# Kernel optimization log

Measured on AMD Instinct MI355X. Metric: run time of the kernel, lower is better.

The kernel has to match this reference:

```python
import jax, jax.numpy as jnp
from jax import lax
import numpy as np

D_MODEL = 1024
BATCH = 1
SEQ = 16384
DEPTH = 2
DEC_BATCH = 32
DEC_SEQ = 1
PAST_LEN = 16384

PLE_DIM = 256
D_FF = 2816
RMS_EPS = 1e-6
NEG_BIG = -1e30
MIN_F = 1e-30
A_HEADS = 8
A_HEAD_DIM = 64
A_CONFIGS = ((128, 1), (512, 4), (2048, 16))
A_MAX_WINDOW = 2048
B_HEADS = 4
B_KEY_DIM = 128
B_VAL_DIM = 64
C_HEADS = 4
C_KEY_DIM = 32
C_VAL_DIM = 64
C_GATE_RANK = 16
C_GATE_TEMP = 16.0
CHUNK = 64

A_WIDTH = A_HEADS * A_HEAD_DIM
B_WIDTH = B_HEADS * B_VAL_DIM
C_WIDTH = C_HEADS * C_VAL_DIM
D_MIX = A_WIDTH + B_WIDTH + C_WIDTH
PROJ_SIZES = (A_WIDTH, A_WIDTH, A_WIDTH,
              B_HEADS * B_KEY_DIM, B_HEADS * B_KEY_DIM, B_WIDTH, B_WIDTH,
              C_HEADS * C_KEY_DIM, C_HEADS * C_KEY_DIM, C_WIDTH, C_GATE_RANK, C_WIDTH)
PROJ_WIDTH = sum(PROJ_SIZES)


def rms_norm(x, g):
    xf = x.astype(jnp.float32)
    y = xf * lax.rsqrt(jnp.mean(xf * xf, axis=-1, keepdims=True) + RMS_EPS)
    return (y * g.astype(jnp.float32)).astype(x.dtype)


def swiglu(x, wg, wu, wd):
    return (jax.nn.silu(x @ wg) * (x @ wu)) @ wd


def alibi_slopes():
    return 2.0 ** (-8.0 * jnp.arange(1, A_HEADS + 1, dtype=jnp.float32) / A_HEADS)


def split_projection(z):
    cuts = [int(c) for c in np.cumsum(PROJ_SIZES)[:-1]]
    return jnp.split(z, cuts, axis=-1)


def dilated_attn_prompt(q, k, v, window, dil, slopes):
    b, t, h, e = q.shape
    sub = window // dil
    blk = sub
    span = dil * blk
    t_pad = -(-t // span) * span
    pad = ((0, 0), (0, t_pad - t), (0, 0), (0, 0))
    q, k, v = jnp.pad(q, pad), jnp.pad(k, pad), jnp.pad(v, pad)
    nb = t_pad // span
    shp = (b, nb, blk, dil, h, e)
    qb, kb, vb = q.reshape(shp), k.reshape(shp), v.reshape(shp)

    def with_prev(a):
        prev = jnp.pad(a, ((0, 0), (1, 0), (0, 0), (0, 0), (0, 0), (0, 0)))[:, :-1]
        return jnp.concatenate([prev, a], axis=2)

    kk, vv = with_prev(kb), with_prev(vb)
    s = jnp.einsum('bnqrhe,bnkrhe->bnrhqk', qb, kk).astype(jnp.float32)
    qi = jnp.arange(blk)[:, None]
    ki = jnp.arange(2 * blk)[None, :]
    j = qi + blk - ki
    band = (j >= 0) & (j <= sub)
    key_sub = jnp.arange(nb)[:, None, None] * blk + ki[None] - blk
    valid = band[None] & (key_sub >= 0)
    bias = -slopes[:, None, None] * (j * dil).astype(jnp.float32)[None]
    s = jnp.where(valid[None, :, None, None], s + bias, NEG_BIG)
    mx = jnp.max(s, axis=-1, keepdims=True)
    p = jnp.exp(s - mx)
    den = jnp.sum(p, axis=-1, keepdims=True)
    o = jnp.einsum('bnrhqk,bnkrhe->bnqrhe', p / den, vv.astype(jnp.float32))
    lse = (mx + jnp.log(den))[..., 0]
    o = o.reshape(b, t_pad, h, e)[:, :t]
    lse = jnp.transpose(lse, (0, 1, 4, 2, 3)).reshape(b, t_pad, h)[:, :t]
    return o, lse


def dilated_attn_sample(q, k_all, v_all, n_past, window, dil, slopes):
    s_len = q.shape[1]
    sub = window // dil
    jj = jnp.arange(sub + 1)
    idx = n_past + jnp.arange(s_len)[:, None] - jj[None] * dil
    valid = idx >= 0
    idx = jnp.maximum(idx, 0)
    kg = k_all[:, idx]
    vg = v_all[:, idx]
    sc = jnp.einsum('bqhe,bqjhe->bqhj', q, kg).astype(jnp.float32)
    sc = sc - slopes[:, None] * (jj * dil).astype(jnp.float32)[None]
    sc = jnp.where(valid[None, :, None, :], sc, NEG_BIG)
    mx = jnp.max(sc, axis=-1, keepdims=True)
    p = jnp.exp(sc - mx)
    den = jnp.sum(p, axis=-1, keepdims=True)
    o = jnp.einsum('bqhj,bqjhe->bqhe', p / den, vg.astype(jnp.float32))
    lse = (mx + jnp.log(den))[..., 0]
    return o, lse


def merge_by_denominator(outs, lses):
    w = jax.nn.softmax(jnp.stack(lses, axis=0), axis=0)
    return jnp.einsum('cbth,cbthe->bthe', w, jnp.stack(outs, axis=0))


def gated_linear_recurrence(q, k, v, log_f, s0):
    b, t, h, dk = q.shape
    dv = v.shape[-1]
    c = min(CHUNK, t)
    t_pad = -(-t // c) * c
    nc = t_pad // c

    def chunks(a):
        a = jnp.pad(a.astype(jnp.float32), ((0, 0), (0, t_pad - t), (0, 0), (0, 0)))
        return jnp.moveaxis(a.reshape(b, nc, c, h, a.shape[-1]), 1, 0)

    causal = jnp.tril(jnp.ones((c, c), dtype=bool))

    def step(state, inp):
        qc, kc, vc, gc = inp
        g_cum = jnp.cumsum(gc, axis=1)
        diff = g_cum[:, :, None] - g_cum[:, None, :]
        decay = jnp.exp(jnp.where(causal[None, :, :, None, None], diff, NEG_BIG))
        att = jnp.einsum('bthk,btshk->bths', qc, decay * kc[:, None])
        o = (jnp.einsum('bths,bshv->bthv', att, vc)
             + jnp.einsum('bthk,bhkv->bthv', qc * jnp.exp(g_cum), state))
        g_last = g_cum[:, -1]
        new_state = (jnp.exp(g_last)[..., None] * state
                     + jnp.einsum('bshk,bshv->bhkv', kc * jnp.exp(g_last[:, None] - g_cum), vc))
        return new_state, o

    s_fin, o = lax.scan(step, s0.astype(jnp.float32),
                        (chunks(q), chunks(k), chunks(v), chunks(log_f)))
    o = jnp.moveaxis(o, 0, 1).reshape(b, t_pad, h, dv)[:, :t]
    return o.astype(v.dtype), s_fin


def mixing(hn, w_in, lb, b_norm, c_w_gate, c_gate_bias, c_norm, w_out, k_past, v_past, b_state0, c_state0):
    bsz, t, _ = hn.shape
    aq, ak, av, bq, bf, bi, bg, cq, ck, cv, clr, cg = split_projection(hn @ w_in)

    def heads(a, n):
        return a.reshape(bsz, t, n, -1)

    aq = heads(aq, A_HEADS) * (A_HEAD_DIM ** -0.5)
    ak = heads(ak, A_HEADS)
    av = heads(av, A_HEADS)
    slopes = alibi_slopes()
    if k_past is None:
        res = [dilated_attn_prompt(aq, ak, av, w, d, slopes) for (w, d) in A_CONFIGS]
    else:
        k_all = jnp.concatenate([k_past.astype(ak.dtype), ak], axis=1)
        v_all = jnp.concatenate([v_past.astype(av.dtype), av], axis=1)
        n_past = k_past.shape[1]
        res = [dilated_attn_sample(aq, k_all, v_all, n_past, w, d, slopes) for (w, d) in A_CONFIGS]
    o_a = merge_by_denominator([r[0] for r in res], [r[1] for r in res])
    o_a = o_a.reshape(bsz, t, A_WIDTH).astype(hn.dtype)

    z = heads(bf, B_HEADS).astype(jnp.float32)
    f_b = lb + (1.0 - lb) * jax.nn.sigmoid(z)
    log_f = jnp.log(jnp.maximum(f_b, MIN_F))
    k_b = 1.0 - f_b
    q_b = jax.nn.silu(heads(bq, B_HEADS))
    i_b = heads(bi, B_HEADS)
    o_b, s_b = gated_linear_recurrence(q_b, k_b, i_b, log_f, b_state0)
    o_b = rms_norm(o_b, b_norm.reshape(B_HEADS, B_VAL_DIM)) * jax.nn.sigmoid(heads(bg, B_HEADS))

    q_c = heads(cq, C_HEADS) * (C_KEY_DIM ** -0.5)
    k_c = heads(ck, C_HEADS)
    v_c = heads(cv, C_HEADS)
    g_c = jax.nn.log_sigmoid((clr @ c_w_gate + c_gate_bias).astype(jnp.float32)) / C_GATE_TEMP
    o_c, s_c = gated_linear_recurrence(q_c, k_c, v_c, heads(g_c, C_HEADS), c_state0)
    o_c = rms_norm(o_c, c_norm.reshape(C_HEADS, C_VAL_DIM)) * jax.nn.silu(heads(cg, C_HEADS))

    mixed = jnp.concatenate([o_a, o_b.reshape(bsz, t, B_WIDTH), o_c.reshape(bsz, t, C_WIDTH)], axis=-1)
    return mixed @ w_out, ak, av, s_b, s_c


def run_trunk(x, p, prm, lb_all, k_cache, v_cache, s_b_in, s_c_in):
    bsz, t, _ = x.shape
    h = x
    k_rows, v_rows, sb_out, sc_out = [], [], [], []
    for i in range(DEPTH):
        h = h + 0.5 * swiglu(rms_norm(h, prm['ffn1_norm'][i]), prm['ffn1_w_gate'][i],
                             prm['ffn1_w_up'][i], prm['ffn1_w_down'][i])
        if k_cache is None:
            k_past, v_past = None, None
            sb0 = jnp.zeros((bsz, B_HEADS, B_KEY_DIM, B_VAL_DIM), jnp.float32)
            sc0 = jnp.zeros((bsz, C_HEADS, C_KEY_DIM, C_VAL_DIM), jnp.float32)
        else:
            k_past, v_past, sb0, sc0 = k_cache[i], v_cache[i], s_b_in[i], s_c_in[i]
        mixed, ak, av, sb, sc = mixing(rms_norm(h, prm['mix_norm'][i]), prm['w_in'][i], lb_all[i],
                                       prm['b_out_norm'][i], prm['c_w_gate'][i], prm['c_gate_bias'][i],
                                       prm['c_out_norm'][i], prm['w_out'][i], k_past, v_past, sb0, sc0)
        h = h + mixed
        h = h + 0.5 * swiglu(rms_norm(h, prm['ffn2_norm'][i]), prm['ffn2_w_gate'][i],
                             prm['ffn2_w_up'][i], prm['ffn2_w_down'][i])
        hn = rms_norm(h, prm['ple_norm'][i])
        h = h + jax.nn.sigmoid(hn @ prm['ple_w_gate'][i]) * (p[i].astype(h.dtype) @ prm['ple_w_proj'][i])
        if k_cache is None:
            keep = min(A_MAX_WINDOW, t)
            ak, av = ak[:, t - keep:], av[:, t - keep:]
        k_rows.append(ak)
        v_rows.append(av)
        sb_out.append(sb)
        sc_out.append(sc)
    y = rms_norm(h, prm['final_norm'])
    return y, jnp.stack(k_rows), jnp.stack(v_rows), jnp.stack(sb_out), jnp.stack(sc_out)


def setup_inputs(seed: int = 0) -> dict:
    key = jax.random.key(seed)
    keys = list(jax.random.split(key, 40))

    def nrm(shape, scale):
        return scale * jax.random.normal(keys.pop(), shape, jnp.float32)

    n_buf = min(A_MAX_WINDOW, PAST_LEN)
    L = DEPTH
    return {
        'x_prompt': nrm((BATCH, SEQ, D_MODEL), 1.0),
        'x_sample': nrm((DEC_BATCH, DEC_SEQ, D_MODEL), 1.0),
        'cache_k_a': nrm((L, DEC_BATCH, n_buf, A_HEADS, A_HEAD_DIM), 1.0),
        'cache_v_a': nrm((L, DEC_BATCH, n_buf, A_HEADS, A_HEAD_DIM), 1.0),
        'state_b': nrm((L, DEC_BATCH, B_HEADS, B_KEY_DIM, B_VAL_DIM), 0.5),
        'state_c': nrm((L, DEC_BATCH, C_HEADS, C_KEY_DIM, C_VAL_DIM), 0.5),
        'p_prompt': nrm((L, BATCH, SEQ, PLE_DIM), 1.0),
        'p_sample': nrm((L, DEC_BATCH, DEC_SEQ, PLE_DIM), 1.0),
        'ffn1_norm': 1.0 + nrm((L, D_MODEL), 0.02),
        'ffn1_w_gate': nrm((L, D_MODEL, D_FF), D_MODEL ** -0.5),
        'ffn1_w_up': nrm((L, D_MODEL, D_FF), D_MODEL ** -0.5),
        'ffn1_w_down': nrm((L, D_FF, D_MODEL), D_FF ** -0.5),
        'mix_norm': 1.0 + nrm((L, D_MODEL), 0.02),
        'w_in': nrm((L, D_MODEL, PROJ_WIDTH), D_MODEL ** -0.5),
        'lb_logits': nrm((L, B_HEADS, B_KEY_DIM), 1.0),
        'b_out_norm': 1.0 + nrm((L, B_WIDTH), 0.02),
        'c_w_gate': nrm((L, C_GATE_RANK, C_HEADS * C_KEY_DIM), C_GATE_RANK ** -0.5),
        'c_gate_bias': nrm((L, C_HEADS * C_KEY_DIM), 0.1),
        'c_out_norm': 1.0 + nrm((L, C_WIDTH), 0.02),
        'w_out': nrm((L, D_MIX, D_MODEL), D_MIX ** -0.5),
# ... rest of the reference not shown
```

## Files before the change

kernel.hip:

```cpp
#include <hip/hip_runtime.h>
#include <hip/hip_cooperative_groups.h>
#include <cstdio>
#include <cstdint>
namespace cg = cooperative_groups;
namespace pg8 {
#define PG8_LAS __attribute__((address_space(3)))
typedef unsigned short bf16_t;
typedef short bf16x8 __attribute__((ext_vector_type(8)));
typedef float f32x4 __attribute__((ext_vector_type(4)));
typedef unsigned u32x4 __attribute__((ext_vector_type(4)));
constexpr int BM = 256, BK = 64, HALF = 128, HTB = HALF * BK * 2  , STAGE_BYTES = 8 * HTB, NXCD = 8, WGM = 8;

__host__ __device__ __forceinline__ int lds_byte(int r, int c) { const int st = (r >> 4) * 2 + (c >> 5), rr = r & 15, cc = c & 31, ob = rr * 64 + cc * 2; return st * 1024 + (ob ^ (((ob >> 9) & 1) << 5)); }
__host__ __device__ __forceinline__ void stage_rc(int b, int& R, int& C) { const int st = b / 1024, sb = b % 1024, swz = sb ^ (((sb >> 9) & 1) << 5); R = (st >> 1) * 16 + swz / 64; C = (st & 1) * 32 + (swz % 64) / 2; }
__host__ __device__ __forceinline__ int perm32(int rho) { const int n = rho >> 4, i = rho & 15; return 8 * (i >> 2) + 4 * n + (i & 3); }

struct Unit { int pm, pn; };
struct Gemm { const bf16_t* A; const bf16_t* Bt; int M, N, K; };

struct StaticOrder {
    int nM, nN, nwg, G, c;
    __host__ __device__ void init(int M, int N, int G_, int c_) { nM = M / BM; nN = N / BM; nwg = nM * nN; G = G_; c = c_; }
    __host__ __device__ bool next(int i, Unit& u) const {
        const long L = (long)i * G + c; if (L >= nwg) return false;
// ... 304 lines not shown
            PG8_BAR; PG8_WAIT_L(0); PG8_MMA(0, 1, At, B1); PG8_BAR;
            PG8_LDA(At, 1, 1); PG8_STAGE(PG8_SA(1, 0), a3, voffA);
            PG8_BAR; PG8_WAIT_L(0); PG8_MMA(1, 0, At, B0); PG8_BAR; PG8_SCHED;
            PG8_STAGE(PG8_SB(1, 1), b3 + hstep, voffB);
            PG8_WAIT_V(6); PG8_BAR; PG8_MMA(1, 1, At, B1); PG8_BAR;
            }
        }
        if constexpr (ALIGN_EPI) { if (wr == 0) PG8_BAR; }
        if constexpr (!Epi::AFTER_DRAIN) { E(acc, cur, wr, wc, fr, fq); S.done(cur); }
        if (!has_next) break;
#pragma unroll
        for (int a = 0; a < 2; ++a)
#pragma unroll
            for (int b = 0; b < 2; ++b)
#pragma unroll
                for (int m = 0; m < 4; ++m)
#pragma unroll
                    for (int n = 0; n < 2; ++n) acc[a][b][m][n] = (f32x4){0.f, 0.f, 0.f, 0.f};
        cur = nxt; cA = nA; cB = nB; ++ui;
        if constexpr (ALIGN_EPI) { if (wr == 1) PG8_BAR; }
    }
    PG8_WAIT_V(0);
    if constexpr (!ALIGN_EPI) { if (wr == 0) PG8_BAR; }
    PG8_BAR;
    if constexpr (Epi::AFTER_DRAIN) { E.fused(acc, cur, wr, wc, fr, fq, lds, wid, lane); S.done(cur); }
#undef PG8_SA
#undef PG8_SB
#undef PG8_STAGE
#undef PG8_LDA
#undef PG8_LDB
#undef PG8_MMA
#undef PG8_WAIT_V
#undef PG8_WAIT_L
#undef PG8_BAR
#undef PG8_SCHED
}
}

using pg8::bf16_t; using pg8::bf16x8; using pg8::f32x4; using pg8::u32x4; using pg8::f32x16; using pg8::cvt_pk_bf16; using pg8::fsigmoid; using pg8::fsilu; using pg8::RMS_EPS;
typedef float f32x2 __attribute__((ext_vector_type(2)));
typedef unsigned u32x2 __attribute__((ext_vector_type(2)));
constexpr int T = 16384, DM = 1024, FF = 2816, PW = 3856, NPAD = 4096, NS = 32, NCH = 256  , NCHB = 128  ;
constexpr int NTHR = 512, NWAVES = 8;
constexpr int LDS_BYTES = 147456;

constexpr size_t O_YP = 0, O_YS = 16777216, O_KAP = O_YS + 32768, O_VAP = O_KAP + 2097152, O_SBP = O_VAP + 2097152, O_SCP = O_SBP + 65536,
                 O_KAS = O_SCP + 16384, O_VAS = O_KAS + 32768, O_SBS = O_VAS + 32768, O_SCS = O_SBS + 2097152, O_END = O_SCS + 524288;
constexpr size_t al256(size_t x) { return (x + 255) & ~(size_t)255; }
constexpr size_t SZ_W1GU = (size_t)5632 * 1024 * 2, SZ_W1D = (size_t)1024 * 2816 * 2, SZ_WIN = (size_t)4096 * 1024 * 2, SZ_WOUT = (size_t)1024 * 1024 * 2, SZ_WPG = SZ_WOUT, SZ_WPP = (size_t)1024 * 256 * 2;
constexpr size_t WL_W1GU = 0, WL_W1D = WL_W1GU + SZ_W1GU, WL_WIN = WL_W1D + SZ_W1D, WL_WOUT = WL_WIN + SZ_WIN, WL_W2GU = WL_WOUT + SZ_WOUT, WL_W2D = WL_W2GU + SZ_W1GU,
                 WL_WPG = WL_W2D + SZ_W1D, WL_WPP = WL_WPG + SZ_WPG, WL_SIZE = WL_WPP + SZ_WPP;
constexpr size_t WS_W = 0;
constexpr size_t WS_HB0 = al256(WS_W + 2 * WL_SIZE), WS_HB1 = WS_HB0 + (size_t)T * DM * 2;
constexpr size_t WS_ACT = WS_HB1 + (size_t)T * DM * 2;
constexpr size_t WS_QB = WS_ACT + (size_t)T * FF * 2, WS_KB = WS_QB + (size_t)T * 512 * 2, WS_VB = WS_KB + (size_t)T * 512 * 2;
constexpr size_t WS_ZF = WS_VB + (size_t)T * 512 * 2;
constexpr size_t WS_OC = WS_ZF + (size_t)T * 2560 * 4, WS_LSE = WS_OC + (size_t)3 * T * 512 * 2;
constexpr size_t WS_MIX = WS_LSE + (size_t)3 * T * 8 * 4;
constexpr size_t WS_PB = WS_MIX + (size_t)T * DM * 2;
constexpr size_t WS_UB = WS_PB + (size_t)2 * T * 256 * 2, WS_UC = WS_UB + (size_t)NCH * 32768 * 4, WS_AB = WS_UC + (size_t)NCH * 8192 * 4, WS_AC = WS_AB + (size_t)NCH * 512 * 4;
constexpr size_t WS_SSQ0 = WS_AC + (size_t)NCH * 128 * 4, WS_SSQ1 = WS_SSQ0 + (size_t)T * 16 * 4;
constexpr size_t WS_PP = WS_SSQ1 + (size_t)T * 16 * 4;
constexpr size_t WS_LB = WS_PP + (size_t)T * DM * 4;
constexpr size_t WS_HSB0 = WS_LB + 4096, WS_HSB1 = WS_HSB0 + (size_t)NS * DM * 2, WS_ACTS = WS_HSB1 + (size_t)NS * DM * 2, WS_ZS = WS_ACTS + al256((size_t)NS * FF * 2),
                 WS_MIXS = WS_ZS + (size_t)NS * NPAD * 4, WS_PSB = WS_MIXS + (size_t)NS * DM * 2, WS_SSQS0 = WS_PSB + (size_t)2 * NS * 256 * 2, WS_SSQS1 = WS_SSQS0 + (size_t)NS * 32 * 4,
                 WS_BAR = al256(WS_SSQS1 + (size_t)NS * 32 * 4), WS_BAR_BYTES = 16384, WS_FCB = WS_BAR + WS_BAR_BYTES, WS_END = WS_FCB + (size_t)T * 128 * 4;

struct Args { const float* in[28]; float* out; unsigned char* ws; };

#define LWAIT() asm volatile("s_waitcnt lgkmcnt(0)" ::: "memory")
__device__ __forceinline__ float wave_sum(float v) {
#pragma unroll
    for (int o = 1; o < 64; o <<= 1) v += __shfl_xor(v, o);
    return v;
}
__device__ __forceinline__ unsigned pk2(float lo, float hi) { return cvt_pk_bf16(lo, hi); }

__device__ __forceinline__ int map_row(int kind, int n) {
    if (kind == 1) return 256 * (n >> 7) + (n & 127);
    if (kind == 2) return 256 * (n >> 7) + (n & 127) + 128;
    if (kind == 3) return n < 3584 ? n : (n < 3600 ? 3840 + (n - 3584) : 3584 + (n - 3600));
    return n;
}
struct TrDesc { const float* W; const float* gain; bf16_t* WT; int K, N, kind, item; };
__device__ __forceinline__ void tr_load(const TrDesc& d, float (&wv)[32], int lane) {
    const int nblk = (d.N + 31) / 32, kb = d.item / nblk, nb = d.item % nblk, k0 = 64 * kb, n0 = 32 * nb;
    const int n = n0 + (lane & 31); const bool ok = n < d.N;
    const float* wp = d.W + (size_t)(k0 + (lane >> 5)) * d.N + (ok ? n : 0);
#pragma unroll
    for (int i = 0; i < 32; ++i) wv[i] = wp[(size_t)(2 * i) * d.N];
}
__device__ __forceinline__ void tr_to_lds(const TrDesc& d, const float (&wv)[32], float* scr, int lane) {
    const int nblk = (d.N + 31) / 32, nb = d.item % nblk, n0 = 32 * nb;
    const bool ok = n0 + (lane & 31) < d.N;
#pragma unroll
    for (int i = 0; i < 32; ++i) scr[(2 * i + (lane >> 5)) * 33 + (lane & 31)] = ok ? wv[i] : 0.f;
}
__device__ __forceinline__ void tr_readout(const TrDesc& d, const float* scr, int lane) {
    const int nblk = (d.N + 31) / 32, kb = d.item / nblk, nb = d.item % nblk, k0 = 64 * kb, n0 = 32 * nb;
    const int c = lane & 7;
    f32x4 g0 = (f32x4){1.f, 1.f, 1.f, 1.f}, g1 = g0;
    if (d.gain) { g0 = *(const f32x4*)(d.gain + k0 + 8 * c); g1 = *(const f32x4*)(d.gain + k0 + 8 * c + 4); }
#pragma unroll
    for (int j = 0; j < 4; ++j) {
        const int nl = (lane >> 3) + 8 * j, n = n0 + nl;
        const float* s = scr + (8 * c) * 33 + nl;
        u32x4 o; o.x = pk2(s[0 * 33] * g0[0], s[1 * 33] * g0[1]); o.y = pk2(s[2 * 33] * g0[2], s[3 * 33] * g0[3]); o.z = pk2(s[4 * 33] * g1[0], s[5 * 33] * g1[1]); o.w = pk2(s[6 * 33] * g1[2], s[7 * 33] * g1[3]);
        if (n < d.N) *(u32x4*)(d.WT + (size_t)map_row(d.kind, n) * d.K + k0 + 8 * c) = o;
    }
}

__device__ __forceinline__ void sgemm_tile(const bf16_t* A, const bf16_t* Bt, int K, int n0, float* part, int wave, int lane) {
    const int c32 = lane & 31, hi = lane >> 5, nch = K >> 6;
    f32x16 acc;
#pragma unroll
    for (int i = 0; i < 16; ++i) acc[i] = 0.f;
    for (int ch0 = wave; ch0 < nch; ch0 += 3 * NWAVES) {
        bf16x8 a[3][4], b[3][4];
#pragma unroll
        for (int c = 0; c < 3; ++c) { const int ch = ch0 + c * NWAVES;
            if (ch < nch) { const bf16_t* ap = A + (size_t)c32 * K + ch * 64 + hi * 32; const bf16_t* bp = Bt + (size_t)(n0 + c32) * K + ch * 64 + hi * 32;
#pragma unroll
                for (int j = 0; j < 4; ++j) { a[c][j] = *(const bf16x8*)(ap + 8 * j); b[c][j] = *(const bf16x8*)(bp + 8 * j); } } }
#pragma unroll
        for (int c = 0; c < 3; ++c) { const int ch = ch0 + c * NWAVES;
            if (ch < nch) {
#pragma unroll
                for (int j = 0; j < 4; ++j) acc = __builtin_amdgcn_mfma_f32_32x32x16_bf16(a[c][j], b[c][j], acc, 0, 0, 0); } }
    }
#pragma unroll
    for (int rr = 0; rr < 16; ++rr) { const int row = (rr & 3) + 8 * (rr >> 2) + 4 * hi; part[(wave * 32 + row) * 33 + c32] = acc[rr]; }
}
__device__ __forceinline__ float part_sum(const float* part, int row, int col) {
    float s = 0.f;
#pragma unroll
    for (int w = 0; w < NWAVES; ++w) s += part[(w * 32 + row) * 33 + col];
    return s;
}
__device__ __forceinline__ float row_rinv32(const float* ssqs, int row) {
    const f32x4* p = (const f32x4*)(ssqs + row * 32); float s = 0.f;
#pragma unroll
    for (int i = 0; i < 8; ++i) { const f32x4 a = p[i]; s += (a[0] + a[1]) + (a[2] + a[3]); }
    return rsqrtf(s * (1.0f / 1024.0f) + RMS_EPS);
}
constexpr int PART_FLOATS = 8 * 32 * 33;

#define ATT_LOAD_QK(UNIT) do { const int cfg_ = (UNIT) >> 12, rem_ = (UNIT) & 4095, h_ = rem_ >> 9, blk_ = rem_ & 511, dsh_ = cfg_ * 2, r_ = blk_ & ((1 << dsh_) - 1), i0_ = (blk_ >> dsh_) * 32; \
        const int tq_ = ((i0_ + c32) << dsh_) + r_; \
        _Pragma("unroll") for (int s = 0; s < 4; ++s) qf[s] = *(const bf16x8*)(Qb + (size_t)tq_ * 512 + h_ * 64 + 16 * s + 8 * hi); \
        _Pragma("unroll") for (int kt = 0; kt < 2; ++kt) { int ik = i0_ - 128 + 32 * kt + c32; ik = ik < 0 ? 0 : ik; \
            const bf16_t* kp = Kb + (size_t)((ik << dsh_) + r_) * 512 + h_ * 64 + 8 * hi; \
            _Pragma("unroll") for (int s = 0; s < 4; ++s) kf[kt][s] = *(const bf16x8*)(kp + 16 * s); } } while (0)
__device__ __forceinline__ void attn_units(unsigned char* wsb, int unit0, int nu, unsigned char* vt, int lane) {
    const bf16_t* Qb = (const bf16_t*)(wsb + WS_QB); const bf16_t* Kb = (const bf16_t*)(wsb + WS_KB); const bf16_t* Vb = (const bf16_t*)(wsb + WS_VB);
    bf16_t* Oc = (bf16_t*)(wsb + WS_OC); float* LSE = (float*)(wsb + WS_LSE);
    const int c32 = lane & 31, hi = lane >> 5;
    bf16x8 qf[4], kf[5][4];
    if (nu > 0) ATT_LOAD_QK(unit0);
    for (int ui = 0; ui < nu; ++ui) {
        const int unit = unit0 + ui;
        const int cfg = unit >> 12, rem = unit & 4095, h = rem >> 9, blk = rem & 511;
        const int dsh = cfg * 2, dil = 1 << dsh;
        const int r = blk & (dil - 1), ib = blk >> dsh, i0 = ib * 32;
        const float sl2 = exp2f(-(float)(h + 1)) * (float)dil * 1.4426950408889634f;
        const int tq = ((i0 + c32) << dsh) + r;
        float brr[16];
#pragma unroll
        for (int rr = 0; rr < 16; ++rr) brr[rr] = sl2 * (float)((rr & 3) + 8 * (rr >> 2) + 4 * hi);
#pragma unroll
        for (int kt = 2; kt < 5; ++kt) { int ik = i0 - 128 + 32 * kt + c32; ik = ik < 0 ? 0 : ik;
            const bf16_t* kp = Kb + (size_t)((ik << dsh) + r) * 512 + h * 64 + 8 * hi;
#pragma unroll
            for (int s = 0; s < 4; ++s) kf[kt][s] = *(const bf16x8*)(kp + 16 * s); }
        f32x16 st[5];
#pragma unroll
        for (int kt = 0; kt < 5; ++kt) {
            const float base = -sl2 * (float)(128 + c32 - 32 * kt);
            f32x16 a;
#pragma unroll
            for (int i = 0; i < 16; ++i) a[i] = base + brr[i];
#pragma unroll
            for (int s = 0; s < 4; ++s) a = __builtin_amdgcn_mfma_f32_32x32x16_bf16(kf[kt][s], qf[s], a, 0, 0, 0);
            st[kt] = a;
        }
        u32x4 vreg[3][4];
#pragma unroll
        for (int kt = 0; kt < 3; ++kt)
#pragma unroll
            for (int cc = 0; cc < 4; ++cc) {
                const int chunk = lane + 64 * cc, key = chunk >> 3, part = chunk & 7;
                int ik = i0 - 128 + 32 * kt + key; ik = ik < 0 ? 0 : ik;
                vreg[kt][cc] = *(const u32x4*)(Vb + (size_t)((ik << dsh) + r) * 512 + h * 64 + part * 8);
            }
#pragma unroll
        for (int rr = 0; rr < 16; ++rr) {
            const int kk = (rr & 3) + 8 * (rr >> 2) + 4 * hi;
            st[0][rr] = (kk >= c32) ? st[0][rr] : -1e30f;
            st[4][rr] = (kk <= c32) ? st[4][rr] : -1e30f;
        }
        if (i0 < 128) {
#pragma unroll
            for (int kt = 0; kt < 4; ++kt)
#pragma unroll
                for (int rr = 0; rr < 16; ++rr) { const int kk = (rr & 3) + 8 * (rr >> 2) + 4 * hi; st[kt][rr] = (i0 - 128 + 32 * kt + kk >= 0) ? st[kt][rr] : -1e30f; }
        }
        float mx = -1e30f;
#pragma unroll
        for (int kt = 0; kt < 5; ++kt)
#pragma unroll
            for (int rr = 0; rr < 16; ++rr) mx = fmaxf(mx, st[kt][rr]);
        mx = fmaxf(mx, __shfl_xor(mx, 32));
        float den = 0.f;
        bf16x8 pf[5][2];
#pragma unroll
        for (int kt = 0; kt < 5; ++kt)
#pragma unroll
            for (int s2 = 0; s2 < 2; ++s2) {
                float p[8];
#pragma unroll
                for (int j = 0; j < 8; ++j) { p[j] = __builtin_amdgcn_exp2f(st[kt][8 * s2 + j] - mx); den += p[j]; }
                u32x4 w; w.x = cvt_pk_bf16(p[0], p[1]); w.y = cvt_pk_bf16(p[2], p[3]); w.z = cvt_pk_bf16(p[4], p[5]); w.w = cvt_pk_bf16(p[6], p[7]);
                pf[kt][s2] = __builtin_bit_cast(bf16x8, w);
            }
        den += __shfl_xor(den, 32);
        if (ui + 1 < nu) ATT_LOAD_QK(unit + 1);
        f32x16 o0, o1;
#pragma unroll
        for (int i = 0; i < 16; ++i) { o0[i] = 0.f; o1[i] = 0.f; }
#pragma unroll
        for (int kt = 0; kt < 5; ++kt) {
#pragma unroll
            for (int cc = 0; cc < 4; ++cc) {
                const int chunk = lane + 64 * cc, key = chunk >> 3, part = chunk & 7;
                *(u32x4*)(vt + key * 144 + part * 16) = vreg[kt % 3][cc];
            }
            if (kt < 2) {
#pragma unroll
                for (int cc = 0; cc < 4; ++cc) {
                    const int chunk = lane + 64 * cc, key = chunk >> 3, part = chunk & 7;
                    int ik = i0 - 128 + 32 * (kt + 3) + key; ik = ik < 0 ? 0 : ik;
                    vreg[kt][cc] = *(const u32x4*)(Vb + (size_t)((ik << dsh) + r) * 512 + h * 64 + part * 8);
                }
            }
            LWAIT();
#pragma unroll
            for (int s2 = 0; s2 < 2; ++s2) {
// ... 480 lines not shown
#define EN_EPIPROJ 1
#endif
#ifndef EN_EPIACT
#define EN_EPIACT 1
#endif
#ifndef EN_EPISTASH
#define EN_EPISTASH 1
#endif
#ifndef EN_EPIPLE
#define EN_EPIPLE 1
#endif
#ifndef EN_EPIRES
#define EN_EPIRES 1
#endif


__device__ __forceinline__ int owave(int w) { asm volatile("" : "+s"(w)); return __builtin_amdgcn_readfirstlane(w); }
__device__ __forceinline__ int olane() { int t = (int)__builtin_amdgcn_mbcnt_hi(~0u, __builtin_amdgcn_mbcnt_lo(~0u, 0u)); asm volatile("" : "+v"(t)); return t; }
typedef const Args __attribute__((address_space(4)))* KArgP;
__device__ __forceinline__ KArgP kargs_ptr() { KArgP p = (KArgP)__builtin_amdgcn_kernarg_segment_ptr(); asm volatile("" : "+s"(p)); return p; }
__global__ void __launch_bounds__(NTHR, 2) mega_fwd(Args args) {
    extern __shared__ __attribute__((aligned(16))) unsigned char smem[];
    cg::grid_group grid = cg::this_grid();
    const int wv0 = __builtin_amdgcn_readfirstlane((int)threadIdx.x >> 6);
    __builtin_assume(gridDim.x <= 1024u); __builtin_assume(blockIdx.x < gridDim.x);
#define tid  (owave(wv0) * 64 + olane())
#define lane (olane())
#define wave (owave(wv0))
#define G    ((int)gridDim.x)
#define bid  ((int)blockIdx.x)
#define gw   (bid * NWAVES + wave)
#define NGW  (G * NWAVES)
#define gt   (bid * NTHR + tid)
#define NGT  (G * NTHR)
#define KWS_EARLY (kargs_ptr()->ws)
    {
        volatile LAS unsigned* st0 = (volatile LAS unsigned*)((LAS unsigned char*)smem + 131072 + 256);
        if (threadIdx.x < 2) st0[threadIdx.x] = 0u;
        __syncthreads();
        (void)xcd_barrier_post((unsigned*)(KWS_EARLY + WS_BAR), st0, threadIdx.x == 0);
    }
#define GSYNC() do { XcdBarrier b_; b_.bar = (unsigned*)(KWS + WS_BAR); b_.x = xb_xcc_id(); b_.st = (volatile LAS unsigned*)((LAS unsigned char*)smem + 131072 + 256); xcd_barrier(b_, wv0 == 0 && olane() == 0); } while (0)
#define ldsg ((PG8_LAS unsigned char*)smem)
#define part0 ((float*)smem)
#define part1 (part0 + PART_FLOATS)
#define KIN(i) (kargs_ptr()->in[i])
#define KWS    (kargs_ptr()->ws)
#define KOUT   (kargs_ptr()->out)
#define H      (KOUT + O_YP)
#define HS     (KOUT + O_YS)
#define HB0    ((bf16_t*)(KWS + WS_HB0))
#define HB1    ((bf16_t*)(KWS + WS_HB1))
#define ACT    ((bf16_t*)(KWS + WS_ACT))
#define QB     ((bf16_t*)(KWS + WS_QB))
#define KB     ((bf16_t*)(KWS + WS_KB))
#define VB     ((bf16_t*)(KWS + WS_VB))
#define ZF     ((float*)(KWS + WS_ZF))
#define OC     ((bf16_t*)(KWS + WS_OC))
#define LSE    ((float*)(KWS + WS_LSE))
#define MIX    ((bf16_t*)(KWS + WS_MIX))
#define PB     ((bf16_t*)(KWS + WS_PB))
#define UB     ((float*)(KWS + WS_UB))
#define UC     ((float*)(KWS + WS_UC))
#define AB     ((float*)(KWS + WS_AB))
#define AC     ((float*)(KWS + WS_AC))
#define SSQ0   ((float*)(KWS + WS_SSQ0))
#define SSQ1   ((float*)(KWS + WS_SSQ1))
#define PP     ((float*)(KWS + WS_PP))
#define LB     ((float*)(KWS + WS_LB))
#define HSB0   ((bf16_t*)(KWS + WS_HSB0))
#define HSB1   ((bf16_t*)(KWS + WS_HSB1))
#define ACTS   ((bf16_t*)(KWS + WS_ACTS))
#define ZS     ((float*)(KWS + WS_ZS))
#define MIXS   ((bf16_t*)(KWS + WS_MIXS))
#define PSB    ((bf16_t*)(KWS + WS_PSB))
#define SSQS0  ((float*)(KWS + WS_SSQS0))
#define SSQS1  ((float*)(KWS + WS_SSQS1))
#define WLP(l, off) (KWS + WS_W + (size_t)(l) * WL_SIZE + (off))

    {
        float* scr = (float*)(smem + wave * 16384);
        constexpr int I_GU = 16 * 88, I_DN = 44 * 32, I_IN = 16 * 121, I_SQ = 16 * 32, I_PP = 4 * 32;
        constexpr int PER_L = 2 * I_GU + I_DN + I_IN + I_SQ + 2 * I_GU + I_DN + I_SQ + I_PP;
#define TR_DECODE(D, IT) do { const int l_ = (IT) / PER_L; int r_ = (IT) % PER_L; unsigned char* wl_ = WLP(l_, 0); \
            if (r_ < I_GU) { (D) = TrDesc{KIN(9) + (size_t)l_ * DM * FF, KIN(8) + l_ * DM, (bf16_t*)(wl_ + WL_W1GU), DM, FF, 1, r_}; break; } r_ -= I_GU; \
            if (r_ < I_GU) { (D) = TrDesc{KIN(10) + (size_t)l_ * DM * FF, KIN(8) + l_ * DM, (bf16_t*)(wl_ + WL_W1GU), DM, FF, 2, r_}; break; } r_ -= I_GU; \
            if (r_ < I_DN) { (D) = TrDesc{KIN(11) + (size_t)l_ * FF * DM, nullptr, (bf16_t*)(wl_ + WL_W1D), FF, DM, 0, r_}; break; } r_ -= I_DN; \
            if (r_ < I_IN) { (D) = TrDesc{KIN(13) + (size_t)l_ * DM * PW, KIN(12) + l_ * DM, (bf16_t*)(wl_ + WL_WIN), DM, PW, 3, r_}; break; } r_ -= I_IN; \
            if (r_ < I_SQ) { (D) = TrDesc{KIN(19) + (size_t)l_ * DM * DM, nullptr, (bf16_t*)(wl_ + WL_WOUT), DM, DM, 0, r_}; break; } r_ -= I_SQ; \
            if (r_ < I_GU) { (D) = TrDesc{KIN(21) + (size_t)l_ * DM * FF, KIN(20) + l_ * DM, (bf16_t*)(wl_ + WL_W2GU), DM, FF, 1, r_}; break; } r_ -= I_GU; \
            if (r_ < I_GU) { (D) = TrDesc{KIN(22) + (size_t)l_ * DM * FF, KIN(20) + l_ * DM, (bf16_t*)(wl_ + WL_W2GU), DM, FF, 2, r_}; break; } r_ -= I_GU; \
            if (r_ < I_DN) { (D) = TrDesc{KIN(23) + (size_t)l_ * FF * DM, nullptr, (bf16_t*)(wl_ + WL_W2D), FF, DM, 0, r_}; break; } r_ -= I_DN; \
            if (r_ < I_SQ) { (D) = TrDesc{KIN(25) + (size_t)l_ * DM * DM, KIN(24) + l_ * DM, (bf16_t*)(wl_ + WL_WPG), DM, DM, 0, r_}; break; } r_ -= I_SQ; \
            (D) = TrDesc{KIN(26) + (size_t)l_ * 256 * DM, nullptr, (bf16_t*)(wl_ + WL_WPP), 256, DM, 0, r_}; } while (0)
        {
            int it = gw; bool have = it < 2 * PER_L;
            TrDesc cur{}; float wva[32];
            if (have) { TR_DECODE(cur, it); tr_load(cur, wva, lane); }
            while (have) {
                const int itn = it + NGW; const bool hn = itn < 2 * PER_L;
                TrDesc nxt = cur; float wvb[32];
                tr_to_lds(cur, wva, scr, lane);
                if (hn) { TR_DECODE(nxt, itn); tr_load(nxt, wvb, lane); }
                LWAIT();
                tr_readout(cur, scr, lane);
                LWAIT();
                if (hn) {
#pragma unroll
                    for (int i = 0; i < 32; ++i) wva[i] = wvb[i];
                }
                cur = nxt; it = itn; have = hn;
            }
        }
        for (int i = gt; i < 2 * 30720; i += NGT) { const int l = i / 30720, j = i % 30720;
            *(u32x4*)(WLP(l, WL_WIN) + (size_t)PW * DM * 2 + (size_t)j * 16) = (u32x4){0u, 0u, 0u, 0u}; }
        for (int row = gw; row < T + NS; row += NGW) {
            const bool smp = row >= T; const int rr = smp ? row - T : row;
            const float* xr = (smp ? KIN(1) : KIN(0)) + (size_t)rr * DM;
            float* hr = (smp ? HS : H) + (size_t)rr * DM; bf16_t* br = (smp ? HSB0 : HB0) + (size_t)rr * DM;
            float s = 0.f; f32x4 xv[4];
#pragma unroll
            for (int j = 0; j < 4; ++j) xv[j] = *(const f32x4*)(xr + 256 * j + 4 * lane);
#pragma unroll
            for (int j = 0; j < 4; ++j) { const f32x4 v = xv[j]; if (smp) *(f32x4*)(hr + 256 * j + 4 * lane) = v;
                u32x2 w; w.x = cvt_pk_bf16(v[0], v[1]); w.y = cvt_pk_bf16(v[2], v[3]); *(u32x2*)(br + 256 * j + 4 * lane) = w;
                s += (v[0] * v[0] + v[1] * v[1]) + (v[2] * v[2] + v[3] * v[3]); }
            s = wave_sum(s);
            if (smp) { if (lane < 32) SSQS0[rr * 32 + lane] = (lane == 0) ? s : 0.f; }
            else     { if (lane < 16) SSQ0[(size_t)rr * 16 + lane] = (lane == 0) ? s : 0.f; }
        }
        for (int i0 = gt; i0 < 2 * T * 256 / 8; i0 += 4 * NGT) { f32x4 pa[4], pb[4];
#pragma unroll
            for (int q = 0; q < 4; ++q) { const int i = i0 + q * NGT; const float* p = KIN(6) + (size_t)(i < 2 * T * 256 / 8 ? i : i0) * 8; pa[q] = *(const f32x4*)p; pb[q] = *(const f32x4*)(p + 4); }
#pragma unroll
            for (int q = 0; q < 4; ++q) { const int i = i0 + q * NGT; if (i < 2 * T * 256 / 8) *(u32x4*)(PB + (size_t)i * 8) = pg8::pack8(pa[q], pb[q]); } }
        for (int i = gt; i < 2 * NS * 256 / 8; i += NGT) { const float* p = KIN(7) + (size_t)i * 8; const f32x4 a = *(const f32x4*)p, b = *(const f32x4*)(p + 4); *(u32x4*)(PSB + (size_t)i * 8) = pg8::pack8(a, b); }
        if (gt < 512) { const float l0 = KIN(14)[gt], l1 = KIN(14)[512 + gt], m = fmaxf(l0, l1), e0 = __expf(l0 - m), e1 = __expf(l1 - m), s0 = e0 / (e0 + e1), s1 = e1 / (e0 + e1);
            LB[gt] = fmaxf(s0 - s0, 0.f); LB[512 + gt] = fmaxf((s0 + s1) - s0, 0.f); }
    }
    if (KWS == nullptr) grid.sync();
    GSYNC();

    for (int l = 0; l < 2; ++l) {
#define W1GU ((const bf16_t*)WLP(l, WL_W1GU))
#define W1D  ((const bf16_t*)WLP(l, WL_W1D))
#define WIN  ((const bf16_t*)WLP(l, WL_WIN))
#define WOUT ((const bf16_t*)WLP(l, WL_WOUT))
#define W2GU ((const bf16_t*)WLP(l, WL_W2GU))
#define W2D  ((const bf16_t*)WLP(l, WL_W2D))
#define WPG  ((const bf16_t*)WLP(l, WL_WPG))
#define WPP  ((const bf16_t*)WLP(l, WL_WPP))
#define WGU ((const bf16_t*)WLP(l, ffn ? WL_W2GU : WL_W1GU))
#define WD  ((const bf16_t*)WLP(l, ffn ? WL_W2D : WL_W1D))
#define lbl   (LB + l * 512)
#define bnorm (KIN(15) + l * 256)
#define cwg   (KIN(16) + l * 16 * 128)
#define cbias (KIN(17) + l * 128)
#define cnorm (KIN(18) + l * 256)
        for (int ffn = 0; ffn < 2; ++ffn) {
            if (ffn == 1) {
                {
                    pg8::Gemm g{HB1, WIN, T, NPAD, DM}; pg8::StaticOrder S; S.init(T, NPAD, G, bid);
                    pg8::EpiProj E{KWS, KOUT, l, WS_SSQ1, WS_QB, WS_KB, WS_VB, WS_ZF, O_KAP, O_VAP};

#if EN_EPIPROJ
pg8::gemm_phase<pg8::EpiProj, pg8::StaticOrder, true, true>(ldsg, g, S, E, wv0);
#endif

                    __syncthreads();
                    for (int tile = bid; tile < 121; tile += G) {
                        sgemm_tile(HSB1, WIN, DM, 32 * tile, part0, wave, lane);
                        __syncthreads();
                        { const int row = tid >> 4, c0 = (tid & 15) * 2; const float r = row_rinv32(SSQS1, row);
                          ZS[(size_t)row * NPAD + 32 * tile + c0] = part_sum(part0, row, c0) * r; ZS[(size_t)row * NPAD + 32 * tile + c0 + 1] = part_sum(part0, row, c0 + 1) * r; }
                        __syncthreads();
                    }
                }
                GSYNC();
                {

#if EN_ATT
                    {
                        if (wave >= 4) { for (int task = (wave - 4) * G + bid; task < NCH * 4; task += 4 * G) c_task<false>(ZF, (float*)(KWS + WS_FCB), cwg, cbias, UC, AC, cnorm, MIX, task >> 2, task & 3, (float*)(smem + wave * 14336), lane); }
                        const int q = (3 * 8 * 512) / NGW, rm = (3 * 8 * 512) % NGW, g = gw;
                        if (G == 256) attn_units(KWS, bid * 48 + (wave < 4 ? wave * 7 : 28 + (wave - 4) * 5), wave < 4 ? 7 : 5, smem + wave * 14336, lane);
                        else attn_units(KWS, g * q + (g < rm ? g : rm), q + (g < rm ? 1 : 0), smem + wave * 14336, lane);
                    }
#endif

                    __syncthreads();

#if EN_BL
{ int task = bid; do { b_local(ZF, lbl, UB, AB, task >> 2, task & 3, smem, tid, wave, lane); task += G; } while (task < NCHB * 4); }
#endif

// ... 227 lines not shown
```

Measured before the change: 2.519 ms.

## Drop software prefetch in weight transpose and reorder attention block-to-unit mapping

Measured after the change: 2.484 ms. Within noise of the previous version (-1.4%).

```diff
diff --git a/kernel.hip b/kernel.hip
--- a/kernel.hip
+++ b/kernel.hip
@@ -410,32 +410,29 @@
     if (kind == 3) return n < 3584 ? n : (n < 3600 ? 3840 + (n - 3584) : 3584 + (n - 3600));
     return n;
 }
-struct TrDesc { const float* W; const float* gain; bf16_t* WT; int K, N, kind, item; };
-__device__ __forceinline__ void tr_load(const TrDesc& d, float (&wv)[32], int lane) {
-    const int nblk = (d.N + 31) / 32, kb = d.item / nblk, nb = d.item % nblk, k0 = 64 * kb, n0 = 32 * nb;
-    const int n = n0 + (lane & 31); const bool ok = n < d.N;
-    const float* wp = d.W + (size_t)(k0 + (lane >> 5)) * d.N + (ok ? n : 0);
-#pragma unroll
-    for (int i = 0; i < 32; ++i) wv[i] = wp[(size_t)(2 * i) * d.N];
-}
-__device__ __forceinline__ void tr_to_lds(const TrDesc& d, const float (&wv)[32], float* scr, int lane) {
-    const int nblk = (d.N + 31) / 32, nb = d.item % nblk, n0 = 32 * nb;
-    const bool ok = n0 + (lane & 31) < d.N;
-#pragma unroll
-    for (int i = 0; i < 32; ++i) scr[(2 * i + (lane >> 5)) * 33 + (lane & 31)] = ok ? wv[i] : 0.f;
-}
-__device__ __forceinline__ void tr_readout(const TrDesc& d, const float* scr, int lane) {
-    const int nblk = (d.N + 31) / 32, kb = d.item / nblk, nb = d.item % nblk, k0 = 64 * kb, n0 = 32 * nb;
+__device__ __forceinline__ void tr_item(const float* W, int K, int N, const float* gain, bf16_t* WT, int kind, float* scr, int item, int lane) {
+    const int nblk = (N + 31) / 32, kb = item / nblk, nb = item % nblk, k0 = 64 * kb, n0 = 32 * nb;
     const int c = lane & 7;
+    float wv[32];
+    {
+        const int n = n0 + (lane & 31); const bool ok = n < N;
+        const float* wp = W + (size_t)(k0 + (lane >> 5)) * N + (ok ? n : 0);
+#pragma unroll
+        for (int i = 0; i < 32; ++i) wv[i] = wp[(size_t)(2 * i) * N];
+#pragma unroll
+        for (int i = 0; i < 32; ++i) scr[(2 * i + (lane >> 5)) * 33 + (lane & 31)] = ok ? wv[i] : 0.f;
+    }
     f32x4 g0 = (f32x4){1.f, 1.f, 1.f, 1.f}, g1 = g0;
-    if (d.gain) { g0 = *(const f32x4*)(d.gain + k0 + 8 * c); g1 = *(const f32x4*)(d.gain + k0 + 8 * c + 4); }
+    if (gain) { g0 = *(const f32x4*)(gain + k0 + 8 * c); g1 = *(const f32x4*)(gain + k0 + 8 * c + 4); }
+    LWAIT();
 #pragma unroll
     for (int j = 0; j < 4; ++j) {
         const int nl = (lane >> 3) + 8 * j, n = n0 + nl;
         const float* s = scr + (8 * c) * 33 + nl;
         u32x4 o; o.x = pk2(s[0 * 33] * g0[0], s[1 * 33] * g0[1]); o.y = pk2(s[2 * 33] * g0[2], s[3 * 33] * g0[3]); o.z = pk2(s[4 * 33] * g1[0], s[5 * 33] * g1[1]); o.w = pk2(s[6 * 33] * g1[2], s[7 * 33] * g1[3]);
-        if (n < d.N) *(u32x4*)(d.WT + (size_t)map_row(d.kind, n) * d.K + k0 + 8 * c) = o;
-    }
+        if (n < N) *(u32x4*)(WT + (size_t)map_row(kind, n) * K + k0 + 8 * c) = o;
+    }
+    LWAIT();
 }
 
 __device__ __forceinline__ void sgemm_tile(const bf16_t* A, const bf16_t* Bt, int K, int n0, float* part, int wave, int lane) {
@@ -473,7 +470,7 @@
 }
 constexpr int PART_FLOATS = 8 * 32 * 33;
 
-#define ATT_LOAD_QK(UNIT) do { const int cfg_ = (UNIT) >> 12, rem_ = (UNIT) & 4095, h_ = rem_ >> 9, blk_ = rem_ & 511, dsh_ = cfg_ * 2, r_ = blk_ & ((1 << dsh_) - 1), i0_ = (blk_ >> dsh_) * 32; \
+#define ATT_LOAD_QK(UNIT) do { const int cfg_ = (UNIT) >> 12, rem_ = (UNIT) & 4095, h_ = rem_ >> 9, blk_ = rem_ & 511, dsh_ = cfg_ * 2, r_ = blk_ >> (9 - dsh_), i0_ = (blk_ & ((512 >> dsh_) - 1)) * 32; \
         const int tq_ = ((i0_ + c32) << dsh_) + r_; \
         _Pragma("unroll") for (int s = 0; s < 4; ++s) qf[s] = *(const bf16x8*)(Qb + (size_t)tq_ * 512 + h_ * 64 + 16 * s + 8 * hi); \
         _Pragma("unroll") for (int kt = 0; kt < 2; ++kt) { int ik = i0_ - 128 + 32 * kt + c32; ik = ik < 0 ? 0 : ik; \
@@ -489,7 +486,7 @@
         const int unit = unit0 + ui;
         const int cfg = unit >> 12, rem = unit & 4095, h = rem >> 9, blk = rem & 511;
         const int dsh = cfg * 2, dil = 1 << dsh;
-        const int r = blk & (dil - 1), ib = blk >> dsh, i0 = ib * 32;
+        const int r = blk >> (9 - dsh), ib = blk & ((512 >> dsh) - 1), i0 = ib * 32;
         const float sl2 = exp2f(-(float)(h + 1)) * (float)dil * 1.4426950408889634f;
         const int tq = ((i0 + c32) << dsh) + r;
         float brr[16];
@@ -1136,35 +1133,19 @@
         float* scr = (float*)(smem + wave * 16384);
         constexpr int I_GU = 16 * 88, I_DN = 44 * 32, I_IN = 16 * 121, I_SQ = 16 * 32, I_PP = 4 * 32;
         constexpr int PER_L = 2 * I_GU + I_DN + I_IN + I_SQ + 2 * I_GU + I_DN + I_SQ + I_PP;
-#define TR_DECODE(D, IT) do { const int l_ = (IT) / PER_L; int r_ = (IT) % PER_L; unsigned char* wl_ = WLP(l_, 0); \
-            if (r_ < I_GU) { (D) = TrDesc{KIN(9) + (size_t)l_ * DM * FF, KIN(8) + l_ * DM, (bf16_t*)(wl_ + WL_W1GU), DM, FF, 1, r_}; break; } r_ -= I_GU; \
-            if (r_ < I_GU) { (D) = TrDesc{KIN(10) + (size_t)l_ * DM * FF, KIN(8) + l_ * DM, (bf16_t*)(wl_ + WL_W1GU), DM, FF, 2, r_}; break; } r_ -= I_GU; \
-            if (r_ < I_DN) { (D) = TrDesc{KIN(11) + (size_t)l_ * FF * DM, nullptr, (bf16_t*)(wl_ + WL_W1D), FF, DM, 0, r_}; break; } r_ -= I_DN; \
-            if (r_ < I_IN) { (D) = TrDesc{KIN(13) + (size_t)l_ * DM * PW, KIN(12) + l_ * DM, (bf16_t*)(wl_ + WL_WIN), DM, PW, 3, r_}; break; } r_ -= I_IN; \
-            if (r_ < I_SQ) { (D) = TrDesc{KIN(19) + (size_t)l_ * DM * DM, nullptr, (bf16_t*)(wl_ + WL_WOUT), DM, DM, 0, r_}; break; } r_ -= I_SQ; \
-            if (r_ < I_GU) { (D) = TrDesc{KIN(21) + (size_t)l_ * DM * FF, KIN(20) + l_ * DM, (bf16_t*)(wl_ + WL_W2GU), DM, FF, 1, r_}; break; } r_ -= I_GU; \
-            if (r_ < I_GU) { (D) = TrDesc{KIN(22) + (size_t)l_ * DM * FF, KIN(20) + l_ * DM, (bf16_t*)(wl_ + WL_W2GU), DM, FF, 2, r_}; break; } r_ -= I_GU; \
-            if (r_ < I_DN) { (D) = TrDesc{KIN(23) + (size_t)l_ * FF * DM, nullptr, (bf16_t*)(wl_ + WL_W2D), FF, DM, 0, r_}; break; } r_ -= I_DN; \
-            if (r_ < I_SQ) { (D) = TrDesc{KIN(25) + (size_t)l_ * DM * DM, KIN(24) + l_ * DM, (bf16_t*)(wl_ + WL_WPG), DM, DM, 0, r_}; break; } r_ -= I_SQ; \
-            (D) = TrDesc{KIN(26) + (size_t)l_ * 256 * DM, nullptr, (bf16_t*)(wl_ + WL_WPP), 256, DM, 0, r_}; } while (0)
-        {
-            int it = gw; bool have = it < 2 * PER_L;
-            TrDesc cur{}; float wva[32];
-            if (have) { TR_DECODE(cur, it); tr_load(cur, wva, lane); }
-            while (have) {
-                const int itn = it + NGW; const bool hn = itn < 2 * PER_L;
-                TrDesc nxt = cur; float wvb[32];
-                tr_to_lds(cur, wva, scr, lane);
-                if (hn) { TR_DECODE(nxt, itn); tr_load(nxt, wvb, lane); }
-                LWAIT();
-                tr_readout(cur, scr, lane);
-                LWAIT();
-                if (hn) {
-#pragma unroll
-                    for (int i = 0; i < 32; ++i) wva[i] = wvb[i];
-                }
-                cur = nxt; it = itn; have = hn;
-            }
+        for (int it = gw; it < 2 * PER_L; it += NGW) {
+            const int l = it / PER_L; int r = it % PER_L;
+            unsigned char* wl = WLP(l, 0);
+            if (r < I_GU) { tr_item(KIN(9) + (size_t)l * DM * FF, DM, FF, KIN(8) + l * DM, (bf16_t*)(wl + WL_W1GU), 1, scr, r, lane); continue; } r -= I_GU;
+            if (r < I_GU) { tr_item(KIN(10) + (size_t)l * DM * FF, DM, FF, KIN(8) + l * DM, (bf16_t*)(wl + WL_W1GU), 2, scr, r, lane); continue; } r -= I_GU;
+            if (r < I_DN) { tr_item(KIN(11) + (size_t)l * FF * DM, FF, DM, nullptr, (bf16_t*)(wl + WL_W1D), 0, scr, r, lane); continue; } r -= I_DN;
+            if (r < I_IN) { tr_item(KIN(13) + (size_t)l * DM * PW, DM, PW, KIN(12) + l * DM, (bf16_t*)(wl + WL_WIN), 3, scr, r, lane); continue; } r -= I_IN;
+            if (r < I_SQ) { tr_item(KIN(19) + (size_t)l * DM * DM, DM, DM, nullptr, (bf16_t*)(wl + WL_WOUT), 0, scr, r, lane); continue; } r -= I_SQ;
+            if (r < I_GU) { tr_item(KIN(21) + (size_t)l * DM * FF, DM, FF, KIN(20) + l * DM, (bf16_t*)(wl + WL_W2GU), 1, scr, r, lane); continue; } r -= I_GU;
+            if (r < I_GU) { tr_item(KIN(22) + (size_t)l * DM * FF, DM, FF, KIN(20) + l * DM, (bf16_t*)(wl + WL_W2GU), 2, scr, r, lane); continue; } r -= I_GU;
+            if (r < I_DN) { tr_item(KIN(23) + (size_t)l * FF * DM, FF, DM, nullptr, (bf16_t*)(wl + WL_W2D), 0, scr, r, lane); continue; } r -= I_DN;
+            if (r < I_SQ) { tr_item(KIN(25) + (size_t)l * DM * DM, DM, DM, KIN(24) + l * DM, (bf16_t*)(wl + WL_WPG), 0, scr, r, lane); continue; } r -= I_SQ;
+            tr_item(KIN(26) + (size_t)l * 256 * DM, 256, DM, nullptr, (bf16_t*)(wl + WL_WPP), 0, scr, r, lane);
         }
         for (int i = gt; i < 2 * 30720; i += NGT) { const int l = i / 30720, j = i % 30720;
             *(u32x4*)(WLP(l, WL_WIN) + (size_t)PW * DM * 2 + (size_t)j * 16) = (u32x4){0u, 0u, 0u, 0u}; }
```
